# Optimization experiments

Measured on AMD Instinct MI355X. Metric: run time of the kernel, lower is better.

## Reference

```python
import math
import jax, jax.numpy as jnp
from jax import lax
import numpy as np

D_MODEL = 2048
BATCH = 4
SEQ = 4096
DEPTH = 2

CTX_LEN = 256
GRID_W = 64
NORM_EPS = 1e-6

HY_WIDTH = D_MODEL
HY_EMB = 33
HY_BANDS = (HY_EMB - 1) // 2
HY_FILTER_HIDDEN = 64
HY_FAST_DECAY_PCT = 0.3
HY_SLOW_DECAY_PCT = 1.5
HY_DECAY_TARGET = 1e-2

RET_HEADS = 8
RET_QK_DIM = D_MODEL // RET_HEADS
RET_V_DIM = 2 * D_MODEL // RET_HEADS
RET_QK_WIDTH = RET_HEADS * RET_QK_DIM
RET_V_WIDTH = RET_HEADS * RET_V_DIM
RET_CHUNK = 128
ROPE_BASE = 10000.0

SPLIT_SIZES = (RET_QK_WIDTH, RET_QK_WIDTH, RET_V_WIDTH, RET_V_WIDTH, 3 * HY_WIDTH, HY_WIDTH, 2 * D_MODEL)
IN_WIDTH = sum(SPLIT_SIZES)
ADA_WIDTH = 3 * D_MODEL


def rmsnorm(x, g):
    xf = x.astype(jnp.float32)
    y = xf * lax.rsqrt(jnp.mean(xf * xf, axis=-1, keepdims=True) + NORM_EPS)
    return (y * g.astype(jnp.float32)).astype(x.dtype)


def ada_modulation(cond, ada_w, ada_b):
    mod = jax.nn.silu(cond) @ ada_w + ada_b
    return jnp.split(mod, 3, axis=-1)


def short_conv(u, w, b):
    L = u.shape[1]
    up = jnp.pad(u, ((0, 0), (1, 1), (0, 0)))
    return up[:, 0:L] * w[0] + up[:, 1:L + 1] * w[1] + up[:, 2:L + 2] * w[2] + b


def hyena_filters(L, w1, b1, w2, b2, w3, b3, freq, w_out):
    t = jnp.linspace(0.0, 1.0, L, dtype=jnp.float32)[:, None]
    ang = 2.0 * math.pi * jnp.arange(L, dtype=jnp.float32)[:, None] / L
    f = jnp.linspace(1e-4, HY_BANDS - 1, HY_BANDS, dtype=jnp.float32)[None, :]
    z = jnp.concatenate([t, jnp.cos(f * ang), -jnp.sin(f * ang)], axis=-1).astype(w1.dtype)
    h = jnp.sin(freq * (z @ w1 + b1))
    h = jnp.sin(freq * (h @ w2 + b2))
    h = jnp.sin(freq * (h @ w3 + b3))
    h = (h @ w_out).astype(jnp.float32)
    max_decay = math.log(HY_DECAY_TARGET) / HY_FAST_DECAY_PCT
    min_decay = math.log(HY_DECAY_TARGET) / HY_SLOW_DECAY_PCT
    deltas = jnp.abs(jnp.linspace(min_decay, max_decay, HY_WIDTH, dtype=jnp.float32))
    window = jnp.exp(-t * deltas[None, :])
    return h[:, :HY_WIDTH] * window, h[:, HY_WIDTH:] * window


def fft_long_conv(u, hf, hb):
    L, C = hf.shape
    k = jnp.concatenate([hf, jnp.zeros((1, C), jnp.float32), hb[1:][::-1]], axis=0)
    kf = jnp.fft.rfft(k, n=2 * L, axis=0)
    uf = jnp.fft.rfft(u.astype(jnp.float32), n=2 * L, axis=1)
    y = jnp.fft.irfft(uf * kf[None], n=2 * L, axis=1)[:, :L]
    return y.astype(u.dtype)


def to_heads(u, d):
    B, L, _ = u.shape
    return u.reshape(B, L, RET_HEADS, d).transpose(0, 2, 1, 3).astype(jnp.float32)


def rotary_2d(u, row, col):
    dh = u.shape[-1]
    half, quarter = dh // 2, dh // 4
    inv = 1.0 / (ROPE_BASE ** (jnp.arange(quarter, dtype=jnp.float32) / quarter))

    def rot(part, pos):
        a = pos[:, None] * inv[None, :]
        cos, sin = jnp.cos(a), jnp.sin(a)
        p1, p2 = part[..., :quarter], part[..., quarter:]
        return jnp.concatenate([p1 * cos - p2 * sin, p1 * sin + p2 * cos], axis=-1)

    return jnp.concatenate([rot(u[..., :half], row), rot(u[..., half:], col)], axis=-1)


def retention_scan(q, k, v, log_gamma, s0):
    B, H, L, _ = q.shape
    dv = v.shape[-1]
    n = L // RET_CHUNK

    def chunks(u):
        return u.reshape(B, H, n, RET_CHUNK, u.shape[-1]).transpose(2, 0, 1, 3, 4)

    idx = jnp.arange(RET_CHUNK, dtype=jnp.float32)
    lg = log_gamma.astype(jnp.float32)[:, None]
    diff = idx[:, None] - idx[None, :]
    inner_decay = jnp.where(diff >= 0, jnp.exp(lg[:, :, None] * jnp.maximum(diff, 0.0)), 0.0)
    q_decay = jnp.exp(lg * (idx + 1.0))[:, :, None]
    k_decay = jnp.exp(lg * (RET_CHUNK - 1.0 - idx))[:, :, None]
    chunk_decay = jnp.exp(lg * RET_CHUNK)[:, :, None]

    def step(s, blk):
        qi, ki, vi = blk
        scores = jnp.einsum('bhqd,bhkd->bhqk', qi, ki) * inner_decay
        o = jnp.einsum('bhqk,bhkv->bhqv', scores, vi) + jnp.einsum('bhqd,bhdv->bhqv', qi * q_decay, s)
        s = s * chunk_decay + jnp.einsum('bhkd,bhkv->bhdv', ki * k_decay, vi)
        return s, o

    s, o = lax.scan(step, s0, (chunks(q), chunks(k), chunks(v)))
    return o.transpose(1, 2, 0, 3, 4).reshape(B, H, L, dv), s


def head_rmsnorm(o):
    return o * lax.rsqrt(jnp.mean(o * o, axis=-1, keepdims=True) + NORM_EPS)


def mixer(h, rope_pos, s0_f, s0_b, w_in, conv_w, conv_b, f_w1, f_b1, f_w2, f_b2, f_w3, f_b3,
          f_freq, f_wout, hy_bias, log_decay, w_hy_out, w_ret_out, w_o):
    B, L, _ = h.shape
    points = np.cumsum(SPLIT_SIZES)[:-1].tolist()
    q, k, v, ret_gate, hy_in, hy_gate, merge_gate = jnp.split(h @ w_in, points, axis=-1)

    hf, hb = hyena_filters(L, f_w1, f_b1, f_w2, f_b2, f_w3, f_b3, f_freq, f_wout)
    hv, hx0, hx1 = jnp.split(short_conv(hy_in, conv_w, conv_b), 3, axis=-1)
    hv = hv * hx1
    hv = fft_long_conv(hv, hf, hb) + hy_bias * hv
    hy_y = hv * hx0

    q = to_heads(q, RET_QK_DIM)
    k = to_heads(k, RET_QK_DIM) * (RET_QK_DIM ** -0.5)
    v = to_heads(v, RET_V_DIM)
    if rope_pos is not None:
        q = rotary_2d(q, rope_pos[0], rope_pos[1])
        k = rotary_2d(k, rope_pos[0], rope_pos[1])
    o_f, s_f = retention_scan(q, k, v, log_decay[0], s0_f)
    o_b, s_b = retention_scan(jnp.flip(q, 2), jnp.flip(k, 2), jnp.flip(v, 2), log_decay[1], s0_b)
    o = head_rmsnorm(o_f + jnp.flip(o_b, 2))
    ret_y = o.transpose(0, 2, 1, 3).reshape(B, L, RET_V_WIDTH).astype(h.dtype)

    g_hy, g_ret = jnp.split(merge_gate, 2, axis=-1)
    hy_out = (hy_y * jax.nn.silu(hy_gate)) @ w_hy_out
    ret_out = (ret_y * jax.nn.silu(ret_gate)) @ w_ret_out
    out = (jax.nn.sigmoid(g_hy) * hy_out + jax.nn.sigmoid(g_ret) * ret_out) @ w_o
    return out, s_f, s_b


def context_states(h_ctx, w_in, log_decay):
    kv = h_ctx @ w_in[:, RET_QK_WIDTH:2 * RET_QK_WIDTH + RET_V_WIDTH]
    k, v = jnp.split(kv, [RET_QK_WIDTH], axis=-1)
    k = to_heads(k, RET_QK_DIM) * (RET_QK_DIM ** -0.5)
    v = to_heads(v, RET_V_DIM)
    L = k.shape[2]
    pos = jnp.arange(L, dtype=jnp.float32)
    w_f = jnp.exp(log_decay[0][:, None] * (L - 1.0 - pos))
    w_b = jnp.exp(log_decay[1][:, None] * pos)
    s_f = jnp.einsum('bhld,hl,bhlv->bhdv', k, w_f, v)
    s_b = jnp.einsum('bhld,hl,bhlv->bhdv', k, w_b, v)
    return s_f, s_b


def setup_inputs(seed: int = 0) -> dict:
    key = jax.random.key(seed)
    ks = jax.random.split(key, 24)
    f32 = jnp.float32

    def nrm(k, shape, s):
        return jax.random.normal(k, shape, f32) * s

    base_decay = np.log(-np.log(1.0 - 2.0 ** (-5.0 - np.arange(RET_HEADS)))).astype(np.float32)
    return {
        "x": nrm(ks[0], (BATCH, SEQ, D_MODEL), 1.0),
        "c": nrm(ks[1], (BATCH, D_MODEL), 1.0),
        "ctx": nrm(ks[2], (BATCH, CTX_LEN, D_MODEL), 1.0),
        "c_ctx": nrm(ks[3], (D_MODEL,), 1.0),
        "ln_g": 1.0 + nrm(ks[4], (DEPTH, D_MODEL), 0.02),
        "ada_w": nrm(ks[5], (DEPTH, D_MODEL, ADA_WIDTH), 0.5 * D_MODEL ** -0.5),
        "ada_b": nrm(ks[6], (DEPTH, ADA_WIDTH), 0.02),
        "w_in": nrm(ks[7], (DEPTH, D_MODEL, IN_WIDTH), D_MODEL ** -0.5),
        "hy_conv_w": nrm(ks[8], (DEPTH, 3, 3 * HY_WIDTH), 3.0 ** -0.5),
        "hy_conv_b": nrm(ks[9], (DEPTH, 3 * HY_WIDTH), 0.02),
        "hy_filt_w1": nrm(ks[10], (DEPTH, HY_EMB, HY_FILTER_HIDDEN), HY_EMB ** -0.5),
        "hy_filt_b1": nrm(ks[11], (DEPTH, HY_FILTER_HIDDEN), 0.02),
        "hy_filt_w2": nrm(ks[12], (DEPTH, HY_FILTER_HIDDEN, HY_FILTER_HIDDEN), HY_FILTER_HIDDEN ** -0.5),
        "hy_filt_b2": nrm(ks[13], (DEPTH, HY_FILTER_HIDDEN), 0.02),
        "hy_filt_w3": nrm(ks[14], (DEPTH, HY_FILTER_HIDDEN, HY_FILTER_HIDDEN), HY_FILTER_HIDDEN ** -0.5),
        "hy_filt_b3": nrm(ks[15], (DEPTH, HY_FILTER_HIDDEN), 0.02),
        "hy_filt_freq": 1.0 + nrm(ks[16], (DEPTH, HY_FILTER_HIDDEN), 0.02),
        "hy_filt_wout": nrm(ks[17], (DEPTH, HY_FILTER_HIDDEN, 2 * HY_WIDTH), 0.2 * HY_FILTER_HIDDEN ** -0.5),
        "hy_bias": nrm(ks[18], (DEPTH, HY_WIDTH), 0.1),
        "ret_decay": jnp.asarray(base_decay)[None, None, :] + nrm(ks[19], (DEPTH, 2, RET_HEADS), 0.01),
        "w_hy_out": nrm(ks[20], (DEPTH, HY_WIDTH, D_MODEL), HY_WIDTH ** -0.5),
        "w_ret_out": nrm(ks[21], (DEPTH, RET_V_WIDTH, D_MODEL), RET_V_WIDTH ** -0.5),
        "w_o": nrm(ks[22], (DEPTH, D_MODEL, D_MODEL), D_MODEL ** -0.5),
        "final_g": 1.0 + nrm(ks[23], (D_MODEL,), 0.02),
    }


def reference(x, c, ctx, c_ctx, ln_g, ada_w, ada_b, w_in, hy_conv_w, hy_conv_b, hy_filt_w1,
              hy_filt_b1, hy_filt_w2, hy_filt_b2, hy_filt_w3, hy_filt_b3, hy_filt_freq,
              hy_filt_wout, hy_bias, ret_decay, w_hy_out, w_ret_out, w_o, final_g):
    B, L, _ = x.shape
    rows = L // GRID_W
    row = jnp.repeat(jnp.arange(rows, dtype=jnp.float32), GRID_W)
    col = jnp.tile(jnp.arange(GRID_W, dtype=jnp.float32), rows)
    zero_state = jnp.zeros((B, RET_HEADS, RET_QK_DIM, RET_V_DIM), jnp.float32)

    for i in range(DEPTH):
        log_decay = -jnp.exp(ret_decay[i].astype(jnp.float32))
        mixer_params = (w_in[i], hy_conv_w[i], hy_conv_b[i], hy_filt_w1[i], hy_filt_b1[i],
                        hy_filt_w2[i], hy_filt_b2[i], hy_filt_w3[i], hy_filt_b3[i],
                        hy_filt_freq[i], hy_filt_wout[i], hy_bias[i], log_decay,
                        w_hy_out[i], w_ret_out[i], w_o[i])

        sh_c, sc_c, g_c = ada_modulation(c_ctx[None, None, :], ada_w[i], ada_b[i])
        h_ctx = rmsnorm(ctx, ln_g[i]) * (1.0 + sc_c) + sh_c
        if i < DEPTH - 1:
            out_c, s_ctx_f, s_ctx_b = mixer(h_ctx, None, zero_state, zero_state, *mixer_params)
            ctx_next = ctx + g_c * out_c
        else:
            s_ctx_f, s_ctx_b = context_states(h_ctx, w_in[i], log_decay)
            ctx_next = ctx

        sh, sc, g = ada_modulation(c[:, None, :], ada_w[i], ada_b[i])
        h = rmsnorm(x, ln_g[i]) * (1.0 + sc) + sh
        out, _, _ = mixer(h, (row, col), s_ctx_f, s_ctx_b, *mixer_params)
        x = x + g * out
        ctx = ctx_next

    return rmsnorm(x, final_g)
```

## Files before the change

kernel.hip:

```cpp
#include <hip/hip_runtime.h>
#include <hip/hip_cooperative_groups.h>
#include <cstdio>
namespace cg = cooperative_groups;
#ifndef PROBE
#define PROBE 0
#endif

typedef unsigned short bf16_t;
typedef short bf16x8 __attribute__((ext_vector_type(8)));
typedef float f32x4 __attribute__((ext_vector_type(4)));
typedef float f32x16 __attribute__((ext_vector_type(16)));
typedef unsigned u32x4 __attribute__((ext_vector_type(4)));
typedef unsigned u32x2 __attribute__((ext_vector_type(2)));
typedef short s16x4 __attribute__((ext_vector_type(4)));
#define DI __device__ __forceinline__

DI int otid(int wid) { int t; asm volatile("v_mbcnt_lo_u32_b32 %0, -1, 0\n\tv_mbcnt_hi_u32_b32 %0, -1, %0" : "=v"(t)); return wid * 64 + t; }
DI float wsum(float v, int lane) {
#pragma unroll
  for (int o = 32; o > 0; o >>= 1) v += __int_as_float(__builtin_amdgcn_ds_bpermute((lane ^ o) << 2, __float_as_int(v)));
  return v; }
DI float bf2f(bf16_t u) { return __uint_as_float(((unsigned)u) << 16); }
typedef __bf16 bf16v2 __attribute__((ext_vector_type(2)));
typedef float f32v2 __attribute__((ext_vector_type(2)));
DI unsigned pk2(float lo, float hi) { f32v2 v = {lo, hi}; bf16v2 b = __builtin_convertvector(v, bf16v2); return __builtin_bit_cast(unsigned, b); }
DI bf16_t f2bf(float f) { return (bf16_t)(pk2(f, 0.f) & 0xffffu); }
DI float lo2f(unsigned u) { return __uint_as_float(u << 16); }
DI float hi2f(unsigned u) { return __uint_as_float(u & 0xffff0000u); }
DI float sigmoidf_(float v) { return 1.f / (1.f + __expf(-v)); }
DI float siluf_(float v) { return v / (1.f + __expf(-v)); }

constexpr int DM = 2048, NB = 4, SEQ = 4096, CTXL = 256, NLAT = NB * SEQ, NCTX = NB * CTXL, MT = NLAT + NCTX;
constexpr int INW = 24576, NH = 8, DK = 256, DV = 512, TT = SEQ + CTXL;
constexpr int LOFF = 4128, GLEN = 8320;      constexpr size_t G_LAYER = ((size_t)2048 * 8320 * 2 + 255) & ~(size_t)255;
constexpr int USTR = 6560;

constexpr size_t AL(size_t x) { return (x + 255) & ~(size_t)255; }
constexpr size_t OFF_WTIN = 0;
constexpr size_t OFF_WTHY = OFF_WTIN + AL((size_t)INW * DM * 2);
constexpr size_t OFF_WTRET = OFF_WTHY + AL((size_t)DM * DM * 2);
constexpr size_t OFF_WTO = OFF_WTRET + AL((size_t)DM * 4096 * 2);
constexpr size_t OFF_G = OFF_WTO + AL((size_t)DM * DM * 2);
constexpr size_t OFF_GC = OFF_G + 2 * AL((size_t)DM * GLEN * 2);
constexpr size_t OFF_MOD = OFF_GC + AL((size_t)DM * 512 * 4);
constexpr size_t OFF_H = OFF_MOD + AL((size_t)2 * 5 * 6144 * 4);
constexpr size_t OFF_PQ = OFF_H + AL((size_t)MT * DM * 2);
constexpr size_t OFF_PK = OFF_PQ + AL((size_t)MT * DM * 2);
constexpr size_t OFF_PV = OFF_PK + AL((size_t)MT * DM * 2);
constexpr size_t OFF_PRG = OFF_PV + AL((size_t)MT * 4096 * 2);
constexpr size_t OFF_PHY = OFF_PRG + AL((size_t)MT * 4096 * 2);
constexpr size_t OFF_PHG = OFF_PHY + AL((size_t)MT * 6144 * 2);
constexpr size_t OFF_PMG = OFF_PHG + AL((size_t)MT * DM * 2);
constexpr size_t OFF_KT = OFF_PMG + AL((size_t)MT * 4096 * 2);
constexpr size_t OFF_VT = OFF_KT + AL((size_t)NB * NH * DK * TT * 2);
constexpr size_t OFF_UT = OFF_VT + AL((size_t)NB * NH * DV * TT * 2);
constexpr size_t OFF_UTC = OFF_UT + AL((size_t)DM * NB * SEQ * 2);
constexpr size_t OFF_HV = OFF_UTC + AL((size_t)DM * NB * CTXL * 2);
constexpr size_t OFF_HX0 = OFF_HV + AL((size_t)MT * DM * 2);
constexpr size_t OFF_CTXR = OFF_HX0 + AL((size_t)MT * DM * 2);
constexpr size_t OFF_BAR = OFF_CTXR + AL((size_t)NCTX * DM * 4);
constexpr size_t OFF_CS = OFF_BAR + AL((size_t)3456 * 4);
constexpr size_t WS_NEED = OFF_CS + AL((size_t)4096 * 8);
constexpr size_t OFF_OF = OFF_KT, OFF_OB = OFF_PHY, OFF_T1 = OFF_PHY + AL((size_t)MT * 4096 * 2);

struct Params {
  const float *x, *c, *ctx, *c_ctx, *ln_g, *ada_w, *ada_b, *w_in, *conv_w, *conv_b, *fw1, *fb1, *fw2, *fb2, *fw3, *fb3, *ffreq, *fwout, *hy_bias, *ret_decay, *w_hy_out, *w_ret_out, *w_o, *final_g;
  float* out;
  unsigned char* ws;
  int wid, pad_;
};


#define XB_TMO      128
#define XB_XCNT(j)  (256  + 64 * (j))
#define XB_XSUB(j)  (1280 + 64 * (j))
#define XB_XGEN(j)  (2304 + 64 * (j))
#define XB_TOP      3328
#define XB_TOPGEN   3392
#define XCD_BAR_WORDS 3456
#define XB_SPIN_CAP (1u << 18)
#define XLAS __attribute__((address_space(3)))
DI unsigned xb_ld(unsigned* p)              { return __hip_atomic_load(p, __ATOMIC_RELAXED, __HIP_MEMORY_SCOPE_AGENT); }
DI unsigned xb_add(unsigned* p, unsigned v) { return __hip_atomic_fetch_add(p, v, __ATOMIC_RELAXED, __HIP_MEMORY_SCOPE_AGENT); }
DI unsigned xb_xcc_id() { return (unsigned)__builtin_amdgcn_s_getreg((3 << 11) | 20) & 0xFu; }
#define XB_SPIN(cond, bar) do { unsigned _sp = 0; while (cond) { __builtin_amdgcn_s_sleep(1); \
    if ((++_sp & 255u) == 0u) { if (xb_ld(&(bar)[XB_TMO])) break; if (_sp > XB_SPIN_CAP) { atomicAdd(&(bar)[XB_TMO], 1u); break; } } } } while (0)
struct XcdBarrier { unsigned* bar; unsigned x; volatile XLAS unsigned* st; };
DI XcdBarrier xcd_barrier_post(unsigned* bar, volatile XLAS unsigned* st, bool leader) {
    XcdBarrier b; b.bar = bar; b.x = xb_xcc_id(); b.st = st;
    if (leader) (void)xb_add(&bar[XB_XCNT(b.x)], 1u);
    return b;
}
DI void xcd_barrier_complete(unsigned* bar, unsigned x, unsigned& nloc, unsigned& nx) {
    const unsigned G = gridDim.x * gridDim.y * gridDim.z;
    unsigned sum, cnt, mine, sp = 0u;
    for (;;) {
        sum = 0u; cnt = 0u; mine = 0u;
#pragma unroll
        for (unsigned j = 0; j < 16; ++j) { const unsigned c = xb_ld(&bar[XB_XCNT(j)]); sum += c; cnt += (c > 0u) ? 1u : 0u; mine = (j == x) ? c : mine; }
        if (sum == G) break;
        __builtin_amdgcn_s_sleep(1);
        if ((++sp & 255u) == 0u) { if (xb_ld(&bar[XB_TMO])) break; if (sp > XB_SPIN_CAP) { atomicAdd(&bar[XB_TMO], 1u); break; } }
    }
    nloc = mine > 0u ? mine : 1u; nx = cnt > 0u ? cnt : 1u;
}
DI void xcd_barrier(const XcdBarrier& b, bool leader) {
    asm volatile("s_waitcnt vmcnt(0)" ::: "memory");
    __syncthreads();
    if (leader) {
        unsigned* bar = b.bar;
        __builtin_amdgcn_s_waitcnt(0);
        unsigned nloc = b.st[0], nx = b.st[1];
        if (nloc == 0u) { xcd_barrier_complete(bar, b.x, nloc, nx); b.st[0] = nloc; b.st[1] = nx; }
        const unsigned old = xb_add(&bar[XB_XSUB(b.x)], 1u);
        const unsigned gen = old / nloc;
        if (old + 1u == (gen + 1u) * nloc) {
            __builtin_amdgcn_fence(__ATOMIC_RELEASE, "agent");
            asm volatile("s_waitcnt vmcnt(0)" ::: "memory");
            const unsigned og = xb_add(&bar[XB_TOP], 1u);
            const unsigned tg = og / nx;
            if (og + 1u == (tg + 1u) * nx) xb_add(&bar[XB_TOPGEN], 1u);
            else XB_SPIN(xb_ld(&bar[XB_TOPGEN]) == tg, bar);
            __builtin_amdgcn_fence(__ATOMIC_ACQUIRE, "agent");
            xb_add(&bar[XB_XGEN(b.x)], 1u);
            asm volatile("s_waitcnt vmcnt(0)" ::: "memory");
        } else {
            XB_SPIN(xb_ld(&bar[XB_XGEN(b.x)]) == gen, bar);
            __builtin_amdgcn_fence(__ATOMIC_ACQUIRE, "agent");
            asm volatile("s_waitcnt vmcnt(0)" ::: "memory");
        }
    }
    __syncthreads();
}

namespace pg8 {
#define PG8_LAS __attribute__((address_space(3)))
constexpr int BM = 256, BK = 64, HALF = 128, HTB = HALF * BK * 2, STAGE_BYTES = 8 * HTB, NXCD = 8, WGM = 8;
__host__ __device__ __forceinline__ int lds_byte(int r, int c) { const int st = (r >> 4) * 2 + (c >> 5), rr = r & 15, cc = c & 31, ob = rr * 64 + cc * 2; return st * 1024 + (ob ^ (((ob >> 9) & 1) << 5)); }
__host__ __device__ __forceinline__ void stage_rc(int b, int& R, int& C) { const int st = b / 1024, sb = b % 1024, swz = sb ^ (((sb >> 9) & 1) << 5); R = (st >> 1) * 16 + swz / 64; C = (st & 1) * 32 + (swz % 64) / 2; }
__host__ __device__ __forceinline__ int perm32(int rho) { const int n = rho >> 4, i = rho & 15; return 8 * (i >> 2) + 4 * n + (i & 3); }
struct Unit { int pm, pn; };
struct Gemm { const bf16_t* A; const bf16_t* Bt; int M, N, K, wid; };
struct Order {
    int nM, nN, nwg, G, c, nx_m, nx_n, x_pn0;
    __device__ void init(int nM_, int nN_, int G_, int c_, int nx_m_, int nx_n_, int x_pn0_) { nM = nM_; nN = nN_; nwg = nM * nN; G = G_; c = c_; nx_m = nx_m_; nx_n = nx_n_; x_pn0 = x_pn0_; }
// ... 409 lines not shown
    __syncthreads();
#undef PC_DECODE
#undef PC_LOAD
  }
}

__device__ void phase_post(const Params& p, int l, unsigned char* shm, int mask) {
  const int tid = otid(p.wid), lane = tid & 63;
  const bf16_t* HV = (const bf16_t*)(p.ws + OFF_HV); const bf16_t* HX0 = (const bf16_t*)(p.ws + OFF_HX0); const bf16_t* PHG = (const bf16_t*)(p.ws + OFF_PHG);
  bf16_t* AH = (bf16_t*)(p.ws + OFF_H); const float* hbias = p.hy_bias + l * 2048;
  if (mask & 1) { float* yt = (float*)shm;
    const bf16_t* UT = (const bf16_t*)(p.ws + OFF_UT);
    const int nit = 256 * 32; u32x4 pre;
#define PA_LOAD(it_) do { const int tk_ = (it_) >> 5, c0_ = ((it_) & 31) * 64, b_ = tk_ >> 6, t0_ = (tk_ & 63) * 64; pre = *(const u32x4*)(UT + ((size_t)(c0_ + (tid >> 3)) * NB + b_) * SEQ + t0_ + (tid & 7) * 8); } while (0)
    if ((int)blockIdx.x < nit) PA_LOAD((int)blockIdx.x);
    for (int it = blockIdx.x; it < nit; it += gridDim.x) {
      const int tk = it >> 5, c0 = (it & 31) * 64, b = tk >> 6, t0 = (tk & 63) * 64, row0 = b * SEQ + t0;
      { const int c = tid >> 3, pc = tid & 7; const u32x4 v = pre; float* d = yt + (pc * 8) * 65 + c;
        d[0] = lo2f(v[0]); d[65] = hi2f(v[0]); d[130] = lo2f(v[1]); d[195] = hi2f(v[1]); d[260] = lo2f(v[2]); d[325] = hi2f(v[2]); d[390] = lo2f(v[3]); d[455] = hi2f(v[3]); }
      if (it + (int)gridDim.x < nit) PA_LOAD(it + (int)gridDim.x);
      __syncthreads();
      { const int cg8 = (tid & 7) * 8, tok = tid >> 3; const size_t o = (size_t)(row0 + tok) * 2048 + c0 + cg8;
        const u32x4 hv = *(const u32x4*)(HV + o), hx = *(const u32x4*)(HX0 + o), hg = *(const u32x4*)(PHG + o);
        const float4 ba = *(const float4*)(hbias + c0 + cg8), bb = *(const float4*)(hbias + c0 + cg8 + 4);
        const float hb[8] = {ba.x, ba.y, ba.z, ba.w, bb.x, bb.y, bb.z, bb.w}; const float* yp = yt + tok * 65 + cg8; u32x4 r;
#pragma unroll
        for (int e = 0; e < 4; ++e) { const float a0 = (yp[2 * e] + hb[2 * e] * lo2f(hv[e])) * lo2f(hx[e]) * siluf_(lo2f(hg[e])), a1 = (yp[2 * e + 1] + hb[2 * e + 1] * hi2f(hv[e])) * hi2f(hx[e]) * siluf_(hi2f(hg[e])); r[e] = pk2(a0, a1); }
        *(u32x4*)(AH + o) = r; }
      __syncthreads();
    }
#undef PA_LOAD
  }
  if (l == 0 && (mask & 2)) { float* gc = (float*)shm; float* us = gc + 32 * 512;
    const bf16_t* UTC = (const bf16_t*)(p.ws + OFF_UTC); const float* GC = (const float*)(p.ws + OFF_GC);
    for (int it = blockIdx.x; it < 16 * 64; it += gridDim.x) {
      const int tk = it >> 6, c0 = (it & 63) * 32, b = tk >> 2, t0 = (tk & 3) * 64, row0 = NLAT + b * CTXL + t0;
#pragma unroll 8
      for (int i = tid; i < 32 * 512; i += 512) gc[i] = GC[(size_t)(c0 + (i >> 9)) * 512 + (i & 511)];
#pragma unroll 8
      for (int i = tid; i < 32 * 256; i += 512) us[i] = bf2f(UTC[((size_t)(c0 + (i >> 8)) * NB + b) * CTXL + (i & 255)]);
      __syncthreads();
      { const int t = tid & 63, cg4 = tid >> 6;
#pragma unroll 1
        for (int e = 0; e < 4; ++e) { const int c = cg4 * 4 + e; const float* g = gc + c * 512 + 256 + t0 + t; const float* u = us + c * 256; float a = 0.f;
#pragma unroll 8
          for (int s = 0; s < 256; ++s) a += u[s] * g[-s];
          const size_t o = (size_t)(row0 + t) * 2048 + c0 + c; const float hv = bf2f(HV[o]);
          AH[o] = f2bf((a + hbias[c0 + c] * hv) * bf2f(HX0[o]) * siluf_(bf2f(PHG[o]))); } }
      __syncthreads();
    }
  }
  if (mask & 4) { bf16_t* OF = (bf16_t*)(p.ws + OFF_OF); const bf16_t* OB = (const bf16_t*)(p.ws + OFF_OB); const bf16_t* RG = (const bf16_t*)(p.ws + OFF_PRG);
    const int gw = blockIdx.x * 8 + (tid >> 6), nw = gridDim.x * 8; const int nrows = (l == 0) ? MT : NLAT;
#pragma unroll 2
    for (int it = gw; it < nrows * 8; it += nw) { const size_t o = (size_t)(it >> 3) * 4096 + (it & 7) * 512 + lane * 8;
      const u32x4 a = *(const u32x4*)(OF + o), bq = *(const u32x4*)(OB + o), g = *(const u32x4*)(RG + o);
      float v[8]; float ss = 0.f;
#pragma unroll
      for (int e = 0; e < 4; ++e) { v[2 * e] = lo2f(a[e]) + lo2f(bq[e]); v[2 * e + 1] = hi2f(a[e]) + hi2f(bq[e]); ss += v[2 * e] * v[2 * e] + v[2 * e + 1] * v[2 * e + 1]; }
      ss = wsum(ss, lane);
      const float rs = rsqrtf(ss * (1.f / 512.f) + 1e-6f);
      u32x4 r;
#pragma unroll
      for (int e = 0; e < 4; ++e) r[e] = pk2(v[2 * e] * rs * siluf_(lo2f(g[e])), v[2 * e + 1] * rs * siluf_(hi2f(g[e])));
      *(u32x4*)(OF + o) = r; }
  }
}

__device__ void phase_conv(const Params& p, int l, unsigned char* shm) {
  const int tid = otid(p.wid), lane = tid & 63, wid = tid >> 6;
  bf16_t* Gs = (bf16_t*)shm;
  bf16_t* Us = (bf16_t*)(shm + 2 * GLEN * 2);
  { unsigned zz = 0u; asm volatile("" : "+v"(zz)); u32x4 z; z[0] = zz; z[1] = zz; z[2] = zz; z[3] = zz; for (int i = tid; i < 2 * 4 * USTR / 8; i += 512) ((u32x4*)Us)[i] = z; }
  __syncthreads();
  const int ch = wid >> 2, q = wid & 3, i = lane & 31, g = lane >> 5, a_l = i >> 2, b = i & 3;
  const bf16_t* G = (const bf16_t*)(p.ws + OFF_G + (size_t)l * G_LAYER); bf16_t* UT = (bf16_t*)(p.ws + OFF_UT);
  const int mb = LOFF - i + 8 * g - 128 * (8 * q + 7);
  const unsigned sh = (unsigned)(mb & 1) * 16u;
  const unsigned* Gd = (const unsigned*)(Gs + ch * GLEN) + (mb >> 1);
  const bf16_t* Ub = Us + (ch * 4 + b) * USTR + 136 * (a_l + 1) + 8 * g;
#define CONV_LDFRAG(dst, n) do { const unsigned* q_ = Gd + 8 * (n); const unsigned d0 = q_[0], d1 = q_[1], d2 = q_[2], d3 = q_[3], d4 = q_[4]; u32x4 r_; \
    r_[0] = __builtin_amdgcn_alignbit(d1, d0, sh); r_[1] = __builtin_amdgcn_alignbit(d2, d1, sh); r_[2] = __builtin_amdgcn_alignbit(d3, d2, sh); r_[3] = __builtin_amdgcn_alignbit(d4, d3, sh); \
    dst = __builtin_bit_cast(bf16x8, r_); } while (0)
  for (int pr = blockIdx.x; pr < 1024; pr += gridDim.x) {
#pragma unroll 4
    for (int m = tid; m < GLEN; m += 512) { unsigned v = *(const unsigned*)(G + (size_t)m * 2048 + 2 * pr); if (m < 33 || m > 8223) v = 0u;
      Gs[m] = (bf16_t)(v & 0xffffu); Gs[GLEN + m] = (bf16_t)(v >> 16); }
    for (int id = tid; id < 2 * 4 * 512; id += 512) { const int cc = id >> 11, bb = (id >> 9) & 3, s8 = id & 511;
      const u32x4 v = *(const u32x4*)(UT + ((size_t)(pr * 2 + cc) * 4 + bb) * SEQ + s8 * 8); const int sp = 1024 + s8 * 8;
      *(u32x4*)(Us + (cc * 4 + bb) * USTR + sp + 8 * (sp >> 7)) = v; }
    __syncthreads();
    bf16x8 W[8]; f32x16 acc[4];
#pragma unroll
    for (int h = 0; h < 4; ++h)
#pragma unroll
      for (int e = 0; e < 16; ++e) acc[h][e] = 0.f;
    CONV_LDFRAG(W[2], -6); CONV_LDFRAG(W[3], -5); CONV_LDFRAG(W[4], -4); CONV_LDFRAG(W[5], -3); CONV_LDFRAG(W[6], -2); CONV_LDFRAG(W[7], -1);
#pragma unroll 1
    for (int it = 0; it < 39; ++it) {
#pragma unroll
      for (int u = 0; u < 8; ++u) {
        CONV_LDFRAG(W[u], it * 8 + u);
        const bf16x8 bf = *(const bf16x8*)(Ub + 136 * it + 16 * u);
#pragma unroll
        for (int h = 0; h < 4; ++h) acc[h] = __builtin_amdgcn_mfma_f32_32x32x16_bf16(W[(u - 2 * h) & 7], bf, acc[h], 0, 0, 0);
      }
    }
    { bf16_t* yrow = UT + ((size_t)(pr * 2 + ch) * 4 + b) * SEQ + 128 * (8 * q + a_l) + 4 * g;
#pragma unroll
      for (int h = 0; h < 4; ++h)
#pragma unroll
        for (int rq = 0; rq < 4; ++rq) { u32x2 o; o[0] = pk2(acc[h][4 * rq], acc[h][4 * rq + 1]); o[1] = pk2(acc[h][4 * rq + 2], acc[h][4 * rq + 3]); *(u32x2*)(yrow + 32 * h + 8 * rq) = o; } }
    __syncthreads();
  }
#undef CONV_LDFRAG
}

template <int KD> DI f32x16 mma_tile(f32x16 acc, const bf16_t* A, int lda, const bf16_t* B, int ldb, int lane) {
  const int r = lane & 31, g8 = (lane >> 5) * 8; const bf16_t* ap = A + r * lda + g8; const bf16_t* bp = B + r * ldb + g8;
#pragma unroll 4
  for (int k0 = 0; k0 < KD; k0 += 16) acc = __builtin_amdgcn_mfma_f32_32x32x16_bf16(*(const bf16x8*)(ap + k0), *(const bf16x8*)(bp + k0), acc, 0, 0, 0);
  return acc;
}
DI bf16x8 tr_frag(const bf16_t* img, int ld, int lane) {
  const int h = lane >> 5, blk = (lane >> 4) & 1, q = (lane & 15) >> 2, pp = lane & 3;
  const bf16_t* a = img + (8 * h + q) * ld + 16 * blk + 4 * pp;
  const s16x4 r0 = __builtin_amdgcn_ds_read_tr16_b64_v4i16((__attribute__((address_space(3))) s16x4*)a);
  const s16x4 r1 = __builtin_amdgcn_ds_read_tr16_b64_v4i16((__attribute__((address_space(3))) s16x4*)(a + 4 * ld));
  bf16x8 f; f[0] = r0[0]; f[1] = r0[1]; f[2] = r0[2]; f[3] = r0[3]; f[4] = r1[0]; f[5] = r1[1]; f[6] = r1[2]; f[7] = r1[3]; return f;
}
__device__ void phase_ret(const Params& p, int l, unsigned char* shm) {
  constexpr int QS = 264, VS = 144, TS = 72;
  const int tid = otid(p.wid), lane = tid & 63, wid = tid >> 6, g = lane >> 5;
  bf16_t* Qs = (bf16_t*)shm; bf16_t* Ks = Qs + 64 * QS; bf16_t* Vs = Ks + 64 * QS; bf16_t* Ps = Vs + 64 * VS; bf16_t* Sts = Ps + 64 * TS;
  const bf16_t* PQ = (const bf16_t*)(p.ws + OFF_PQ); const bf16_t* PK = (const bf16_t*)(p.ws + OFF_PK); const bf16_t* PV = (const bf16_t*)(p.ws + OFF_PV);
  for (int it0 = blockIdx.x; it0 < 256; it0 += gridDim.x) {
    int it = it0;
    if (gridDim.x == 256) { const int xcd = it0 & 7, idx = it0 >> 3; it = ((xcd + 8 * (idx >> 2)) << 2) | (idx & 3); }
    const int sl = it & 3, dir = (it >> 2) & 1, h = (it >> 3) & 7, b = it >> 6;
    const float lg = -expf(p.ret_decay[(l * 2 + dir) * 8 + h]);
    bf16_t* O = (bf16_t*)(p.ws + (dir ? OFF_OB : OFF_OF));
    for (int i = tid; i < 128 * QS / 2; i += 512) ((unsigned*)Sts)[i] = 0u;
    f32x16 S[4], cross;
#pragma unroll
    for (int x = 0; x < 4; ++x)
#pragma unroll
      for (int e = 0; e < 16; ++e) S[x][e] = 0.f;
#pragma unroll
    for (int e = 0; e < 16; ++e) cross[e] = 0.f;
    const float cd = __expf(lg * 64.f);
    const int tid2 = otid(p.wid), ln2 = tid2 & 63, g2 = ln2 >> 5, w2 = tid2 >> 6;
    float mk[16], dkv[2];
#pragma unroll
    for (int e = 0; e < 2; ++e) { const int tok = (tid2 >> 4) + 32 * e; dkv[e] = __expf(lg * (float)(dir ? tok : 63 - tok)); }
    const int wq = w2 & 3, s_tj = wq >> 1, s_ti = wq & 1;
    const int o_tc = w2 >> 1, o_ti = w2 & 1;
    { const int i = s_ti * 32 + (ln2 & 31);
#pragma unroll
      for (int e = 0; e < 16; ++e) { const int j = s_tj * 32 + (e & 3) + 8 * (e >> 2) + 4 * g2; const int diff = dir ? (j - i) : (i - j); mk[e] = diff >= 0 ? __expf(lg * (float)(dir ? -i : i - 63)) : 0.f; } }
    const int qi = o_ti * 32 + (ln2 & 31);
    const float qd = __expf(lg * (float)(dir ? 64 - qi : qi + 1));
    u32x4 rq[4], rk[4], rv[2];
    const unsigned qo_l = (unsigned)(tid >> 5) * 2048u + (unsigned)(h * 256 + (tid & 31) * 8);
    const unsigned vo_l = (unsigned)(tid >> 4) * 4096u + (unsigned)(h * 512 + sl * 128 + (tid & 15) * 8);
#define RET_CHUNK(step_, isctx_, t0_) do { if ((step_) < 4) { isctx_ = true; t0_ = (dir ? 3 - (step_) : (step_)) * 64; } else { isctx_ = false; const int cn_ = (step_) - 4; t0_ = (dir ? 63 - cn_ : cn_) * 64; } } while (0)
#define RET_LOAD(step_) do { bool ic_; int t0n_; RET_CHUNK(step_, ic_, t0n_); const unsigned rw_ = (unsigned)tok_row(b, t0n_, ic_); \
      _Pragma("unroll") for (int e = 0; e < 4; ++e) { rq[e] = *(const u32x4*)(PQ + (rw_ * 2048u + qo_l + (unsigned)e * 32768u)); rk[e] = *(const u32x4*)(PK + (rw_ * 2048u + qo_l + (unsigned)e * 32768u)); } \
      _Pragma("unroll") for (int e = 0; e < 2; ++e) rv[e] = *(const u32x4*)(PV + (rw_ * 4096u + vo_l + (unsigned)e * 131072u)); } while (0)
    RET_LOAD(0);
#pragma unroll 1
    for (int step = 0; step < 68; ++step) {
      bool isctx; int t0; RET_CHUNK(step, isctx, t0);
      const int row0 = tok_row(b, t0, isctx);
      __syncthreads();
#pragma unroll
      for (int e = 0; e < 4; ++e) { const int row = (tid >> 5) + 16 * e, pc = tid & 31; *(u32x4*)(Qs + row * QS + pc * 8) = rq[e]; *(u32x4*)(Ks + row * QS + pc * 8) = rk[e]; }
#pragma unroll
      for (int e = 0; e < 2; ++e) { u32x4 o;
#pragma unroll
        for (int w = 0; w < 4; ++w) o[w] = pk2(lo2f(rv[e][w]) * dkv[e], hi2f(rv[e][w]) * dkv[e]);
        *(u32x4*)(Vs + ((tid >> 4) + 32 * e) * VS + (tid & 15) * 8) = o; }
      if (step + 1 < 68) RET_LOAD(step + 1);
      __syncthreads();
      if (wid < 4) {
        f32x16 sc;
#pragma unroll
        for (int e = 0; e < 16; ++e) sc[e] = 0.f;
        sc = mma_tile<256>(sc, Ks + s_tj * 32 * QS, QS, Qs + s_ti * 32 * QS, QS, lane);
        const int i = s_ti * 32 + (lane & 31);
#pragma unroll
        for (int r4 = 0; r4 < 4; ++r4) { u32x2 o; o[0] = pk2(sc[4 * r4] * mk[4 * r4], sc[4 * r4 + 1] * mk[4 * r4 + 1]); o[1] = pk2(sc[4 * r4 + 2] * mk[4 * r4 + 2], sc[4 * r4 + 3] * mk[4 * r4 + 3]);
          *(u32x2*)(Ps + i * TS + s_tj * 32 + 8 * r4 + 4 * g) = o; }
      }
#pragma unroll
      for (int e = 0; e < 16; ++e) cross[e] = 0.f;
      cross = mma_tile<256>(cross, Sts + o_tc * 32 * QS, QS, Qs + o_ti * 32 * QS, QS, lane);
      __syncthreads();
      { f32x16 in_;
#pragma unroll
        for (int e = 0; e < 16; ++e) in_[e] = 0.f;
        const bf16_t* pb = Ps + (o_ti * 32 + (lane & 31)) * TS + 8 * g;
#pragma unroll
        for (int ks = 0; ks < 4; ++ks) in_ = __builtin_amdgcn_mfma_f32_32x32x16_bf16(tr_frag(Vs + 16 * ks * VS + 32 * o_tc, VS, lane), *(const bf16x8*)(pb + 16 * ks), in_, 0, 0, 0);
        const unsigned ob = (unsigned)(row0 + qi) * 4096u + (unsigned)(h * 512 + sl * 128 + o_tc * 32 + 4 * g);
#pragma unroll
        for (int r4 = 0; r4 < 4; ++r4) { u32x2 o; o[0] = pk2(in_[4 * r4] + qd * cross[4 * r4], in_[4 * r4 + 1] + qd * cross[4 * r4 + 1]); o[1] = pk2(in_[4 * r4 + 2] + qd * cross[4 * r4 + 2], in_[4 * r4 + 3] + qd * cross[4 * r4 + 3]);
          *(u32x2*)(O + (ob + (unsigned)(8 * r4))) = o; } }
      { bf16x8 ka[4];
#pragma unroll
        for (int ks = 0; ks < 4; ++ks) ka[ks] = tr_frag(Ks + 16 * ks * QS + 32 * wid, QS, lane);
#pragma unroll
        for (int x = 0; x < 4; ++x) {
#pragma unroll
          for (int e = 0; e < 16; ++e) S[x][e] *= cd;
#pragma unroll
          for (int ks = 0; ks < 4; ++ks) S[x] = __builtin_amdgcn_mfma_f32_32x32x16_bf16(ka[ks], tr_frag(Vs + 16 * ks * VS + 32 * x, VS, lane), S[x], 0, 0, 0);
          const int c = x * 32 + (lane & 31);
#pragma unroll
          for (int r4 = 0; r4 < 4; ++r4) { u32x2 o; o[0] = pk2(S[x][4 * r4], S[x][4 * r4 + 1]); o[1] = pk2(S[x][4 * r4 + 2], S[x][4 * r4 + 3]); *(u32x2*)(Sts + c * QS + wid * 32 + 8 * r4 + 4 * g) = o; } } }
    }
    __syncthreads();
  }
#undef RET_CHUNK
#undef RET_LOAD
}

__global__ void __launch_bounds__(512, 2) mega(Params p_in) {
  Params p = p_in; p.wid = __builtin_amdgcn_readfirstlane((int)(threadIdx.x >> 6));
  extern __shared__ __attribute__((aligned(16))) unsigned char shm[];
  cg::grid_group grid = cg::this_grid();
  PG8_LAS unsigned char* lds = (PG8_LAS unsigned char*)shm;
  volatile XLAS unsigned* xst = (volatile XLAS unsigned*)(lds + 163824);
  if (otid(p.wid) == 0) { xst[0] = 0u; xst[1] = 0u; }
  __syncthreads();
  const XcdBarrier xb = xcd_barrier_post((unsigned*)(p.ws + OFF_BAR), xst, otid(p.wid) == 0);
  const bf16_t* H = (const bf16_t*)(p.ws + OFF_H);
#pragma unroll 1
  for (int rep = 0; rep < (PROBE == 1 ? 2 : 1); ++rep) { phase_filters(p, shm); phase_mod(p, shm); }
  grid.sync();
  for (int l = 0; l < 2; ++l) {
#pragma unroll 1
    for (int rep = 0; rep < (PROBE == 1 ? 2 : 1); ++rep) { phase_cvt(p, l, shm); phase_norm(p, l); }
    xcd_barrier(xb, otid(p.wid) == 0);
    { pg8::Gemm g; g.wid = p.wid; g.A = H; g.Bt = (const bf16_t*)(p.ws + OFF_WTIN); g.M = MT; g.N = INW; g.K = DM;
      pg8::Order S; S.init(64, 96, (int)gridDim.x, (int)blockIdx.x, 4, l == 0 ? 96 : 24, l == 0 ? 0 : 8);
      EpiG1 E; E.ws = p.ws; pg8::gemm_phase<EpiG1, pg8::Order>(lds, g, S, E); }
    xcd_barrier(xb, otid(p.wid) == 0);
#pragma unroll 1
    for (int rep = 0; rep < (PROBE == 2 ? 2 : 1); ++rep) phase_prep(p, l, shm, rep ? 4 : 7);
    xcd_barrier(xb, otid(p.wid) == 0);
    phase_conv(p, l, shm);
#pragma unroll 1
    for (int rep = 0; rep < (PROBE == 3 ? 2 : 1); ++rep) phase_ret(p, l, shm);
    xcd_barrier(xb, otid(p.wid) == 0);
#pragma unroll 1
    for (int rep = 0; rep < (PROBE == 2 ? 2 : 1); ++rep) phase_post(p, l, shm, rep ? 3 : 7);
    xcd_barrier(xb, otid(p.wid) == 0);
    { const int nM = (l == 0) ? 68 : 64;
      pg8::Order S; S.init(nM, 8, (int)gridDim.x, (int)blockIdx.x, 0, 0, 0);
#pragma unroll 1
      for (int rep = 0; rep < (PROBE == 4 ? 2 : 1); ++rep) {
      { pg8::Gemm g; g.wid = p.wid; g.A = H; g.Bt = (const bf16_t*)(p.ws + OFF_WTHY); g.M = nM * 256; g.N = DM; g.K = DM; EpiG23<0> E; E.ws = p.ws; pg8::gemm_phase<EpiG23<0>, pg8::Order>(lds, g, S, E); }
      { pg8::Gemm g; g.wid = p.wid; g.A = (const bf16_t*)(p.ws + OFF_OF); g.Bt = (const bf16_t*)(p.ws + OFF_WTRET); g.M = nM * 256; g.N = DM; g.K = 4096; EpiG23<1> E; E.ws = p.ws; pg8::gemm_phase<EpiG23<1>, pg8::Order>(lds, g, S, E); }
      }
      xcd_barrier(xb, otid(p.wid) == 0);
      { pg8::Gemm g; g.wid = p.wid; g.A = (const bf16_t*)(p.ws + OFF_T1); g.Bt = (const bf16_t*)(p.ws + OFF_WTO); g.M = nM * 256; g.N = DM; g.K = DM;
        EpiG4 E; E.xin = (l == 0) ? p.x : p.out; E.cin = p.ctx; E.xout = p.out; E.cout = (float*)(p.ws + OFF_CTXR); E.mod = (const float*)(p.ws + OFF_MOD) + (size_t)l * 5 * 6144;
        pg8::gemm_phase<EpiG4, pg8::Order>(lds, g, S, E); } }
    xcd_barrier(xb, otid(p.wid) == 0);
  }
  phase_final(p);
}

extern "C" void kernel_launch(void* const* d_in, const int* in_sizes, int n_in, void* d_out, int out_size, void* d_ws, size_t ws_size, hipStream_t stream) {
  constexpr size_t kDynLds = 163840;
  static int grid_blocks = 0;
  if (!grid_blocks) {
    hipFuncSetAttribute((const void*)mega, hipFuncAttributeMaxDynamicSharedMemorySize, (int)kDynLds);
    int dev = 0, cus = 0, per_cu = 0;
    hipGetDevice(&dev);
    hipDeviceGetAttribute(&cus, hipDeviceAttributeMultiprocessorCount, dev);
    hipOccupancyMaxActiveBlocksPerMultiprocessor(&per_cu, (const void*)mega, 512, kDynLds);
    grid_blocks = cus * (per_cu >= 1 ? 1 : 0);
    if (ws_size < WS_NEED || grid_blocks <= 0) { fprintf(stderr, "workspace %zu < %zu or no occupancy (%d)\n", ws_size, (size_t)WS_NEED, per_cu); grid_blocks = grid_blocks > 0 ? grid_blocks : 256; }
  }
  Params p{};
  p.x = (const float*)d_in[0]; p.c = (const float*)d_in[1]; p.ctx = (const float*)d_in[2]; p.c_ctx = (const float*)d_in[3]; p.ln_g = (const float*)d_in[4];
  p.ada_w = (const float*)d_in[5]; p.ada_b = (const float*)d_in[6]; p.w_in = (const float*)d_in[7]; p.conv_w = (const float*)d_in[8]; p.conv_b = (const float*)d_in[9];
  p.fw1 = (const float*)d_in[10]; p.fb1 = (const float*)d_in[11]; p.fw2 = (const float*)d_in[12]; p.fb2 = (const float*)d_in[13]; p.fw3 = (const float*)d_in[14]; p.fb3 = (const float*)d_in[15];
  p.ffreq = (const float*)d_in[16]; p.fwout = (const float*)d_in[17]; p.hy_bias = (const float*)d_in[18]; p.ret_decay = (const float*)d_in[19];
  p.w_hy_out = (const float*)d_in[20]; p.w_ret_out = (const float*)d_in[21]; p.w_o = (const float*)d_in[22]; p.final_g = (const float*)d_in[23];
  p.out = (float*)d_out; p.ws = (unsigned char*)d_ws;
  void* args[] = {&p};
  (void)hipMemsetAsync((unsigned char*)d_ws + OFF_BAR, 0, (size_t)XCD_BAR_WORDS * 4, stream);
  hipError_t e = hipLaunchCooperativeKernel((void*)mega, dim3(grid_blocks), dim3(512), args, kDynLds, stream);
  if (e != hipSuccess) fprintf(stderr, "cooperative launch failed: %s (grid %d)\n", hipGetErrorString(e), grid_blocks);
}
```

Before: 7.181 ms.

## Prefetch conv tiles into registers and split context rows into dedicated GEMMs

The long-conv phase now loads the next tile's filter and input data into registers while the current tile computes, hiding global-load latency behind MFMA work. In layer 0 the three output GEMMs no longer carry the extra 4 M-tiles of context tokens in the main tiled GEMM. Those rows are handled by a separate 128x64-tile ctx_gemm with its own epilogues for the gate, residual and context update. The intent is to even out tile scheduling across the persistent grid, at the cost of more registers in the conv phase and an additional small GEMM pass. An unused OFF_GS offset is also added.

```diff
diff --git a/kernel.hip b/kernel.hip
--- a/kernel.hip
+++ b/kernel.hip
@@ -61,6 +61,7 @@
 constexpr size_t OFF_BAR = OFF_CTXR + AL((size_t)NCTX * DM * 4);
 constexpr size_t OFF_CS = OFF_BAR + AL((size_t)3456 * 4);
 constexpr size_t WS_NEED = OFF_CS + AL((size_t)4096 * 8);
+constexpr size_t OFF_GS = OFF_KT + AL((size_t)MT * 4096 * 2);
 constexpr size_t OFF_OF = OFF_KT, OFF_OB = OFF_PHY, OFF_T1 = OFF_PHY + AL((size_t)MT * 4096 * 2);
 
 struct Params {
@@ -636,14 +637,19 @@
 #define CONV_LDFRAG(dst, n) do { const unsigned* q_ = Gd + 8 * (n); const unsigned d0 = q_[0], d1 = q_[1], d2 = q_[2], d3 = q_[3], d4 = q_[4]; u32x4 r_; \
     r_[0] = __builtin_amdgcn_alignbit(d1, d0, sh); r_[1] = __builtin_amdgcn_alignbit(d2, d1, sh); r_[2] = __builtin_amdgcn_alignbit(d3, d2, sh); r_[3] = __builtin_amdgcn_alignbit(d4, d3, sh); \
     dst = __builtin_bit_cast(bf16x8, r_); } while (0)
+  unsigned pgv[17]; u32x4 puv[8];
+#define CONV_PREFETCH(pr_) do { \
+    _Pragma("unroll") for (int e = 0; e < 17; ++e) { const int m = tid + 512 * e; unsigned v = 0u; if (m >= 33 && m <= 8223) v = *(const unsigned*)(G + (size_t)m * 2048 + 2 * (pr_)); pgv[e] = v; } \
+    _Pragma("unroll") for (int e = 0; e < 8; ++e) { const int id = tid + 512 * e, cc = id >> 11, bb = (id >> 9) & 3, s8 = id & 511; puv[e] = *(const u32x4*)(UT + ((size_t)((pr_) * 2 + cc) * 4 + bb) * SEQ + s8 * 8); } } while (0)
+  if ((int)blockIdx.x < 1024) CONV_PREFETCH((int)blockIdx.x);
   for (int pr = blockIdx.x; pr < 1024; pr += gridDim.x) {
-#pragma unroll 4
-    for (int m = tid; m < GLEN; m += 512) { unsigned v = *(const unsigned*)(G + (size_t)m * 2048 + 2 * pr); if (m < 33 || m > 8223) v = 0u;
-      Gs[m] = (bf16_t)(v & 0xffffu); Gs[GLEN + m] = (bf16_t)(v >> 16); }
-    for (int id = tid; id < 2 * 4 * 512; id += 512) { const int cc = id >> 11, bb = (id >> 9) & 3, s8 = id & 511;
-      const u32x4 v = *(const u32x4*)(UT + ((size_t)(pr * 2 + cc) * 4 + bb) * SEQ + s8 * 8); const int sp = 1024 + s8 * 8;
-      *(u32x4*)(Us + (cc * 4 + bb) * USTR + sp + 8 * (sp >> 7)) = v; }
+#pragma unroll
+    for (int e = 0; e < 17; ++e) { const int m = tid + 512 * e; if (m < GLEN) { Gs[m] = (bf16_t)(pgv[e] & 0xffffu); Gs[GLEN + m] = (bf16_t)(pgv[e] >> 16); } }
+#pragma unroll
+    for (int e = 0; e < 8; ++e) { const int id = tid + 512 * e, cc = id >> 11, bb = (id >> 9) & 3, s8 = id & 511; const int sp = 1024 + s8 * 8;
+      *(u32x4*)(Us + (cc * 4 + bb) * USTR + sp + 8 * (sp >> 7)) = puv[e]; }
     __syncthreads();
+    if (pr + (int)gridDim.x < 1024) CONV_PREFETCH(pr + (int)gridDim.x);
     bf16x8 W[8]; f32x16 acc[4];
 #pragma unroll
     for (int h = 0; h < 4; ++h)
@@ -668,6 +674,7 @@
     __syncthreads();
   }
 #undef CONV_LDFRAG
+#undef CONV_PREFETCH
 }
 
 template <int KD> DI f32x16 mma_tile(f32x16 acc, const bf16_t* A, int lda, const bf16_t* B, int ldb, int lane) {
@@ -779,6 +786,52 @@
 #undef RET_LOAD
 }
 
+template <int MODE> __device__ void ctx_gemm(const Params& p, const bf16_t* X, int ldx, const bf16_t* W, int K, unsigned char* shm) {
+  constexpr int KC = 128, LD = KC + 8;
+  const int tid = otid(p.wid), lane = tid & 63, wid = tid >> 6, g = lane >> 5;
+  bf16_t* Xs = (bf16_t*)shm; bf16_t* Ws = Xs + 128 * LD;
+  for (int tile = blockIdx.x; tile < 256; tile += gridDim.x) {
+    const int tok0 = (tile >> 5) * 128, n0 = (tile & 31) * 64, wt = wid & 3, wn = wid >> 2;
+    f32x16 acc;
+#pragma unroll
+    for (int e = 0; e < 16; ++e) acc[e] = 0.f;
+    u32x4 xr[4], wr[2];
+    const unsigned xo = (unsigned)(tok0 + (tid >> 4)) * (unsigned)ldx + (unsigned)((tid & 15) * 8);
+    const unsigned wo = (unsigned)(n0 + (tid >> 4)) * (unsigned)K + (unsigned)((tid & 15) * 8);
+#define CG_LOAD(kc_) do { _Pragma("unroll") for (int e = 0; e < 4; ++e) xr[e] = *(const u32x4*)(X + (xo + (unsigned)(32 * e) * (unsigned)ldx + (unsigned)((kc_) * KC))); \
+      _Pragma("unroll") for (int e = 0; e < 2; ++e) wr[e] = *(const u32x4*)(W + (wo + (unsigned)(32 * e) * (unsigned)K + (unsigned)((kc_) * KC))); } while (0)
+    CG_LOAD(0);
+    const int nkc = K / KC;
+#pragma unroll 1
+    for (int kc = 0; kc < nkc; ++kc) {
+      __syncthreads();
+#pragma unroll
+      for (int e = 0; e < 4; ++e) *(u32x4*)(Xs + ((tid >> 4) + 32 * e) * LD + (tid & 15) * 8) = xr[e];
+#pragma unroll
+      for (int e = 0; e < 2; ++e) *(u32x4*)(Ws + ((tid >> 4) + 32 * e) * LD + (tid & 15) * 8) = wr[e];
+      if (kc + 1 < nkc) CG_LOAD(kc + 1);
+      __syncthreads();
+      acc = mma_tile<KC>(acc, Ws + wn * 32 * LD, LD, Xs + wt * 32 * LD, LD, lane);
+    }
+#undef CG_LOAD
+    const int tok = tok0 + wt * 32 + (lane & 31), nb = n0 + wn * 32 + 4 * g;
+    if (MODE < 2) {
+      bf16_t* T1 = (bf16_t*)(p.ws + OFF_T1) + (size_t)(NLAT + tok) * 2048; const bf16_t* MG = (const bf16_t*)(p.ws + OFF_PMG) + (size_t)(NLAT + tok) * 4096 + (MODE ? 2048 : 0);
+#pragma unroll
+      for (int r4 = 0; r4 < 4; ++r4) { const int n = nb + 8 * r4; const u32x2 gg = *(const u32x2*)(MG + n);
+        float r0 = sigmoidf_(lo2f(gg[0])) * acc[4 * r4], r1 = sigmoidf_(hi2f(gg[0])) * acc[4 * r4 + 1], r2 = sigmoidf_(lo2f(gg[1])) * acc[4 * r4 + 2], r3 = sigmoidf_(hi2f(gg[1])) * acc[4 * r4 + 3];
+        if (MODE == 1) { const u32x2 t = *(const u32x2*)(T1 + n); r0 += lo2f(t[0]); r1 += hi2f(t[0]); r2 += lo2f(t[1]); r3 += hi2f(t[1]); }
+        u32x2 o; o[0] = pk2(r0, r1); o[1] = pk2(r2, r3); *(u32x2*)(T1 + n) = o; }
+    } else {
+      const float* cin = p.ctx + (size_t)tok * 2048; float* cout = (float*)(p.ws + OFF_CTXR) + (size_t)tok * 2048; const float* gate = (const float*)(p.ws + OFF_MOD) + 4 * 6144 + 4096;
+#pragma unroll
+      for (int r4 = 0; r4 < 4; ++r4) { const int n = nb + 8 * r4; const f32x4 xv = *(const f32x4*)(cin + n), gv = *(const f32x4*)(gate + n); f32x4 a; a[0] = acc[4 * r4]; a[1] = acc[4 * r4 + 1]; a[2] = acc[4 * r4 + 2]; a[3] = acc[4 * r4 + 3];
+        *(f32x4*)(cout + n) = xv + gv * a; }
+    }
+    __syncthreads();
+  }
+}
+
 __global__ void __launch_bounds__(512, 2) mega(Params p_in) {
   Params p = p_in; p.wid = __builtin_amdgcn_readfirstlane((int)(threadIdx.x >> 6));
   extern __shared__ __attribute__((aligned(16))) unsigned char shm[];
@@ -810,17 +863,20 @@
 #pragma unroll 1
     for (int rep = 0; rep < (PROBE == 2 ? 2 : 1); ++rep) phase_post(p, l, shm, rep ? 3 : 7);
     xcd_barrier(xb, otid(p.wid) == 0);
-    { const int nM = (l == 0) ? 68 : 64;
+    { const int nM = 64;
       pg8::Order S; S.init(nM, 8, (int)gridDim.x, (int)blockIdx.x, 0, 0, 0);
 #pragma unroll 1
       for (int rep = 0; rep < (PROBE == 4 ? 2 : 1); ++rep) {
       { pg8::Gemm g; g.wid = p.wid; g.A = H; g.Bt = (const bf16_t*)(p.ws + OFF_WTHY); g.M = nM * 256; g.N = DM; g.K = DM; EpiG23<0> E; E.ws = p.ws; pg8::gemm_phase<EpiG23<0>, pg8::Order>(lds, g, S, E); }
       { pg8::Gemm g; g.wid = p.wid; g.A = (const bf16_t*)(p.ws + OFF_OF); g.Bt = (const bf16_t*)(p.ws + OFF_WTRET); g.M = nM * 256; g.N = DM; g.K = 4096; EpiG23<1> E; E.ws = p.ws; pg8::gemm_phase<EpiG23<1>, pg8::Order>(lds, g, S, E); }
       }
+      if (l == 0) { ctx_gemm<0>(p, H + (size_t)NLAT * 2048, 2048, (const bf16_t*)(p.ws + OFF_WTHY), 2048, shm);
+                    ctx_gemm<1>(p, (const bf16_t*)(p.ws + OFF_OF) + (size_t)NLAT * 4096, 4096, (const bf16_t*)(p.ws + OFF_WTRET), 4096, shm); }
       xcd_barrier(xb, otid(p.wid) == 0);
       { pg8::Gemm g; g.wid = p.wid; g.A = (const bf16_t*)(p.ws + OFF_T1); g.Bt = (const bf16_t*)(p.ws + OFF_WTO); g.M = nM * 256; g.N = DM; g.K = DM;
         EpiG4 E; E.xin = (l == 0) ? p.x : p.out; E.cin = p.ctx; E.xout = p.out; E.cout = (float*)(p.ws + OFF_CTXR); E.mod = (const float*)(p.ws + OFF_MOD) + (size_t)l * 5 * 6144;
-        pg8::gemm_phase<EpiG4, pg8::Order>(lds, g, S, E); } }
+        pg8::gemm_phase<EpiG4, pg8::Order>(lds, g, S, E); }
+      if (l == 0) ctx_gemm<2>(p, (const bf16_t*)(p.ws + OFF_T1) + (size_t)NLAT * 2048, 2048, (const bf16_t*)(p.ws + OFF_WTO), 2048, shm); }
     xcd_barrier(xb, otid(p.wid) == 0);
   }
   phase_final(p);
```

Result: no change. 7.101 ms (-1.1%).
